# Kernel tuning notes

Hardware: AMD Instinct MI355X
Metric: run time of the kernel (lower is better)

Reference implementation:

```python
"""One inference step of a hybrid streaming encoder trunk (DEPTH layers), run for two request groups that share all weights.

Per layer (pre-RMSNorm, plain residual adds):
  x = x + 1/2 * SwiGLU_1(RMSNorm(x))                      # macaron half-step FFN
  h = RMSNorm(x); p = h @ w_in                            # single combined input projection
      p columns = [v | c_gate | b_gate | (short-conv mixer, D_CONV each)] [u (S5 mixer, D_SSM)] [g_conv | g_ssm (D_MODEL each)]
  y_conv = (b_gate * causal_dwconv3(c_gate * v)) @ w_conv_out          # -> D_MODEL
  y_ssm  = GLU(gelu(Re(C . s_t) + D * u)),  s_t = Abar s_{t-1} + Bbar u_t  # complex-diagonal S5, groups of 16 channels
  x = x + (sigmoid(g_conv) * y_conv + sigmoid(g_ssm) * y_ssm) @ w_o
  x = x + 1/2 * SwiGLU_2(RMSNorm(x))
final RMSNorm.

Inputs:
  x_prompt      (BATCH, SEQ, D_MODEL)          first frames of new streams (no history)
  x_sample      (DEC_BATCH, DEC_SEQ, D_MODEL)  next frames of running streams
  state_conv    (DEPTH, DEC_BATCH, CONV_WIDTH-1, D_CONV)   last 2 short-conv input rows
  state_ssm_re  (DEPTH, DEC_BATCH, N_GROUPS, STATE_DIM)    real part of S5 state
  state_ssm_im  (DEPTH, DEC_BATCH, N_GROUPS, STATE_DIM)    imaginary part of S5 state
  then the weights (leading DEPTH axis except norm_final).
Returns the tuple
  (y_prompt (BATCH, SEQ, D_MODEL), y_sample (DEC_BATCH, DEC_SEQ, D_MODEL),
   conv_prompt (DEPTH, BATCH, 2, D_CONV), ssm_re_prompt (DEPTH, BATCH, N_GROUPS, STATE_DIM), ssm_im_prompt (same),
   conv_sample (DEPTH, DEC_BATCH, 2, D_CONV), ssm_re_sample (DEPTH, DEC_BATCH, N_GROUPS, STATE_DIM), ssm_im_sample (same))
"""
import math
import jax, jax.numpy as jnp
from jax import lax

D_MODEL = 1024
BATCH = 4
SEQ = 4096
DEPTH = 1
DEC_BATCH = 32
DEC_SEQ = 32

D_CONV = 1024
CONV_WIDTH = 3
D_SSM = 1024
GROUP_SIZE = 16
N_GROUPS = D_SSM // GROUP_SIZE
STATE_DIM = 64
D_FF = 2816
N_IN = 3 * D_CONV + D_SSM + 2 * D_MODEL
RMS_EPS = 1e-6
DT_MIN = 1e-3
DT_MAX = 1e-1


def rms_norm(x, g):
    xf = x.astype(jnp.float32)
    y = xf * lax.rsqrt(jnp.mean(xf * xf, axis=-1, keepdims=True) + RMS_EPS)
    return (y * g.astype(jnp.float32)).astype(x.dtype)


def swiglu(h, wg, wu, wd):
    return (jax.nn.silu(h @ wg) * (h @ wu)) @ wd


def short_conv(z, prev, w):
    L = z.shape[1]
    zp = jnp.concatenate([prev.astype(z.dtype), z], axis=1)
    out = w[0] * zp[:, 0:L]
    for k in range(1, CONV_WIDTH):
        out = out + w[k] * zp[:, k:k + L]
    return out, zp[:, L:]


def s5_scan(u, h0, lam_re, lam_im, log_step, b_re, b_im, c_re, c_im, d_skip):
    f32 = jnp.float32
    bsz, L, _ = u.shape
    uf = u.astype(f32)
    ug = uf.reshape(bsz, L, N_GROUPS, GROUP_SIZE)
    lam = lax.complex(lam_re.astype(f32), lam_im.astype(f32))
    step = jnp.exp(log_step.astype(f32))[:, None]
    lam_bar = jnp.exp(lam * step)
    b_bar = ((lam_bar - 1.0) / lam)[..., None] * lax.complex(b_re.astype(f32), b_im.astype(f32))
    bu = lax.complex(jnp.einsum('gpc,blgc->blgp', jnp.real(b_bar), ug),
                     jnp.einsum('gpc,blgc->blgp', jnp.imag(b_bar), ug))
    a = jnp.broadcast_to(lam_bar, bu.shape)

    def combine(left, right):
        a1, b1 = left
        a2, b2 = right
        return a2 * a1, a2 * b1 + b2

    a_cum, h = lax.associative_scan(combine, (a, bu), axis=1)
    if h0 is not None:
        h = h + a_cum * lax.complex(h0[0].astype(f32), h0[1].astype(f32))[:, None]
    c = lax.complex(c_re.astype(f32), c_im.astype(f32))
    y = jnp.real(jnp.einsum('gcp,blgp->blgc', c, h)).reshape(bsz, L, D_SSM)
    y = y + d_skip.astype(f32) * uf
    h_last = h[:, -1]
    return y.astype(u.dtype), jnp.real(h_last).astype(u.dtype), jnp.imag(h_last).astype(u.dtype)


def mixer(h, conv_prev, h0, w_in, w_conv, w_conv_out, lam_re, lam_im, log_step,
          b_re, b_im, c_re, c_im, d_skip, w_glu, w_o):
    proj = h @ w_in
    v, c_gate, b_gate, u, g_conv, g_ssm = jnp.split(
        proj, [D_CONV, 2 * D_CONV, 3 * D_CONV, 3 * D_CONV + D_SSM, 3 * D_CONV + D_SSM + D_MODEL], axis=-1)
    conv_out, conv_state = short_conv(c_gate * v, conv_prev, w_conv)
    y_conv = (b_gate * conv_out) @ w_conv_out
    y_s, s_re, s_im = s5_scan(u, h0, lam_re, lam_im, log_step, b_re, b_im, c_re, c_im, d_skip)
    glu = jax.nn.gelu(y_s) @ w_glu
    y_ssm = glu[..., :D_MODEL] * jax.nn.sigmoid(glu[..., D_MODEL:])
    merged = jax.nn.sigmoid(g_conv) * y_conv + jax.nn.sigmoid(g_ssm) * y_ssm
    return merged @ w_o, conv_state, s_re, s_im


def trunk(x, conv_prev, ssm_re0, ssm_im0, params):
    (norm_ffn1, w_ffn1_gate, w_ffn1_up, w_ffn1_down, norm_mix, w_in, w_conv, w_conv_out,
     ssm_lambda_re, ssm_lambda_im, ssm_log_step, ssm_b_re, ssm_b_im, ssm_c_re, ssm_c_im, ssm_d,
     w_glu, w_o, norm_ffn2, w_ffn2_gate, w_ffn2_up, w_ffn2_down, norm_final) = params
    convs, res, ims = [], [], []
    for l in range(DEPTH):
        x = x + 0.5 * swiglu(rms_norm(x, norm_ffn1[l]), w_ffn1_gate[l], w_ffn1_up[l], w_ffn1_down[l])
        if conv_prev is None:
            prev = jnp.zeros((x.shape[0], CONV_WIDTH - 1, D_CONV), x.dtype)
            h0 = None
        else:
            prev = conv_prev[l]
            h0 = (ssm_re0[l], ssm_im0[l])
        mix, cs, sre, sim = mixer(rms_norm(x, norm_mix[l]), prev, h0, w_in[l], w_conv[l], w_conv_out[l],
                                  ssm_lambda_re[l], ssm_lambda_im[l], ssm_log_step[l], ssm_b_re[l], ssm_b_im[l],
                                  ssm_c_re[l], ssm_c_im[l], ssm_d[l], w_glu[l], w_o[l])
        x = x + mix
        x = x + 0.5 * swiglu(rms_norm(x, norm_ffn2[l]), w_ffn2_gate[l], w_ffn2_up[l], w_ffn2_down[l])
        convs.append(cs)
        res.append(sre)
        ims.append(sim)
    return rms_norm(x, norm_final), jnp.stack(convs), jnp.stack(res), jnp.stack(ims)


def setup_inputs(seed: int = 0) -> dict:
    key = jax.random.key(seed)
    k = jax.random.split(key, 32)
    f32 = jnp.float32

    def nrm(i, shape, scale):
        return jax.random.normal(k[i], shape, f32) * scale

    def gain(i, shape):
        return 1.0 + 0.01 * jax.random.normal(k[i], shape, f32)

    lam_im = jnp.broadcast_to(math.pi * jnp.arange(STATE_DIM, dtype=f32), (DEPTH, N_GROUPS, STATE_DIM))
    return {
        "x_prompt": nrm(0, (BATCH, SEQ, D_MODEL), 1.0),
        "x_sample": nrm(1, (DEC_BATCH, DEC_SEQ, D_MODEL), 1.0),
        "state_conv": nrm(2, (DEPTH, DEC_BATCH, CONV_WIDTH - 1, D_CONV), 1.0),
        "state_ssm_re": nrm(3, (DEPTH, DEC_BATCH, N_GROUPS, STATE_DIM), 0.1),
        "state_ssm_im": nrm(4, (DEPTH, DEC_BATCH, N_GROUPS, STATE_DIM), 0.1),
        "norm_ffn1": gain(5, (DEPTH, D_MODEL)),
        "w_ffn1_gate": nrm(6, (DEPTH, D_MODEL, D_FF), D_MODEL ** -0.5),
        "w_ffn1_up": nrm(7, (DEPTH, D_MODEL, D_FF), D_MODEL ** -0.5),
        "w_ffn1_down": nrm(8, (DEPTH, D_FF, D_MODEL), D_FF ** -0.5),
        "norm_mix": gain(9, (DEPTH, D_MODEL)),
        "w_in": nrm(10, (DEPTH, D_MODEL, N_IN), D_MODEL ** -0.5),
        "w_conv": nrm(11, (DEPTH, CONV_WIDTH, D_CONV), CONV_WIDTH ** -0.5),
        "w_conv_out": nrm(12, (DEPTH, D_CONV, D_MODEL), D_CONV ** -0.5),
        "ssm_lambda_re": -0.5 + nrm(13, (DEPTH, N_GROUPS, STATE_DIM), 0.01),
        "ssm_lambda_im": lam_im + nrm(14, (DEPTH, N_GROUPS, STATE_DIM), 0.01),
        "ssm_log_step": jax.random.uniform(k[15], (DEPTH, N_GROUPS), f32,
                                           minval=math.log(DT_MIN), maxval=math.log(DT_MAX)),
        "ssm_b_re": nrm(16, (DEPTH, N_GROUPS, STATE_DIM, GROUP_SIZE), (2 * GROUP_SIZE) ** -0.5),
        "ssm_b_im": nrm(17, (DEPTH, N_GROUPS, STATE_DIM, GROUP_SIZE), (2 * GROUP_SIZE) ** -0.5),
        "ssm_c_re": nrm(18, (DEPTH, N_GROUPS, GROUP_SIZE, STATE_DIM), STATE_DIM ** -0.5),
        "ssm_c_im": nrm(19, (DEPTH, N_GROUPS, GROUP_SIZE, STATE_DIM), STATE_DIM ** -0.5),
        "ssm_d": nrm(20, (DEPTH, D_SSM), 1.0),
        "w_glu": nrm(21, (DEPTH, D_SSM, 2 * D_MODEL), D_SSM ** -0.5),
        "w_o": nrm(22, (DEPTH, D_MODEL, D_MODEL), D_MODEL ** -0.5),
        "norm_ffn2": gain(23, (DEPTH, D_MODEL)),
        "w_ffn2_gate": nrm(24, (DEPTH, D_MODEL, D_FF), D_MODEL ** -0.5),
        "w_ffn2_up": nrm(25, (DEPTH, D_MODEL, D_FF), D_MODEL ** -0.5),
        "w_ffn2_down": nrm(26, (DEPTH, D_FF, D_MODEL), D_FF ** -0.5),
        "norm_final": gain(27, (D_MODEL,)),
    }


def reference(x_prompt, x_sample, state_conv, state_ssm_re, state_ssm_im,
              norm_ffn1, w_ffn1_gate, w_ffn1_up, w_ffn1_down, norm_mix, w_in, w_conv, w_conv_out,
              ssm_lambda_re, ssm_lambda_im, ssm_log_step, ssm_b_re, ssm_b_im, ssm_c_re, ssm_c_im, ssm_d,
              w_glu, w_o, norm_ffn2, w_ffn2_gate, w_ffn2_up, w_ffn2_down, norm_final):
    params = (norm_ffn1, w_ffn1_gate, w_ffn1_up, w_ffn1_down, norm_mix, w_in, w_conv, w_conv_out,
              ssm_lambda_re, ssm_lambda_im, ssm_log_step, ssm_b_re, ssm_b_im, ssm_c_re, ssm_c_im, ssm_d,
              w_glu, w_o, norm_ffn2, w_ffn2_gate, w_ffn2_up, w_ffn2_down, norm_final)
    y_prompt, conv_p, ssm_re_p, ssm_im_p = trunk(x_prompt, None, None, None, params)
    y_sample, conv_s, ssm_re_s, ssm_im_s = trunk(x_sample, state_conv, state_ssm_re, state_ssm_im, params)
    return (y_prompt, y_sample, conv_p, ssm_re_p, ssm_im_p, conv_s, ssm_re_s, ssm_im_s)
```

## Files before the change

### kernel.hip

```cpp
#include <hip/hip_runtime.h>
#include <cstdio>
#include <cstdint>

#ifndef NSPLIT
#define NSPLIT 8
#endif
#ifndef PG8_SP2
#define PG8_SP2 1
#endif
#ifndef DUP_CONV
#define DUP_CONV 0
#endif
#ifndef MK_N_LAUNCHES
#define MK_N_LAUNCHES 1
#endif

constexpr int MP = 16384, MS = 1024, M = MP + MS;
constexpr int D = 1024, FF = 2816, NIN = 6144, NG = 64, NP = 64;
constexpr int SEQ = 4096, DSEQ = 32, NB = 4, NDB = 32;
constexpr float RMS_EPS = 1e-6f;
constexpr size_t O_Y = 0, O_CONVP = (size_t)M * D, O_SREP = O_CONVP + 8192, O_SIMP = O_SREP + 16384, O_CONVS = O_SIMP + 16384, O_SRES = O_CONVS + 65536, O_SIMS = O_SRES + 131072;

#define GAS __attribute__((address_space(1)))
#define LAS __attribute__((address_space(3)))
// ... 93 lines not shown
__device__ __forceinline__ float rrms_of(const float* ss, int row) { const f32x4 p = *(const f32x4*)(ss + (size_t)row * 4); return rsqrtf(((p[0] + p[1]) + (p[2] + p[3])) * (1.0f / D) + RMS_EPS); }

typedef f32x4 Slice[2][2];
struct EpiSwiGLU {
    static constexpr bool PERM = true, IDEM = true, RSCALE = true, FINAL = false; static constexpr int BATCH = 1;
    bf16_t* H; const float* ss;
    struct In {};
    __device__ __forceinline__ In load(const Unit&, int, int, int, int, int, int) const { return In{}; }
    __device__ __forceinline__ void rows(const Slice& v, const In&, const Unit& u, int ai, int m, int wr, int wc, int fr, int fq, LAS float* scr) const {
        const int rt = ai * HALF + wr * 64 + m * 16 + fr, row = u.pm * BM + rt, col0 = u.pn * HALF + wc * 32 + 8 * fq; const float s = scr[rt], s2 = s * s, sl = -1.4426950409f * s;
        float o[8];
#pragma unroll
        for (int n = 0; n < 2; ++n)
#pragma unroll
            for (int j = 0; j < 4; ++j) { const float gg = v[0][n][j]; o[n * 4 + j] = (gg * v[1][n][j]) * (s2 * __builtin_amdgcn_rcpf(1.0f + __builtin_amdgcn_exp2f(gg * sl))); }
        u32x4 w; w.x = cvt_pk_bf16(o[0], o[1]); w.y = cvt_pk_bf16(o[2], o[3]); w.z = cvt_pk_bf16(o[4], o[5]); w.w = cvt_pk_bf16(o[6], o[7]);
        st16(H + (size_t)row * FF + col0, w);
    }
    __device__ __forceinline__ void finish(const Unit&, LAS unsigned char*, int, int) const {}
};

template <bool BASE_BF16, bool OUT_F32, bool OUT_BF16>
struct EpiResid {
    static constexpr bool PERM = false, IDEM = true, RSCALE = false, FINAL = false; static constexpr int BATCH = BASE_BF16 ? 8 : 4;
    const float* base_p; const float* base_s; const bf16_t* base_b; float* out; bf16_t* xb; float* ss; float alpha;
    struct In { f32x4 b[2][2]; u32x2 w[2][2]; };
    __device__ __forceinline__ In load(const Unit& u, int ai, int m, int wr, int wc, int fr, int fq) const {
        const int row = u.pm * BM + ai * HALF + wr * 64 + m * 16 + fr, col0 = u.pn * BM + wc * 32 + 4 * fq; const size_t off = (size_t)row * D + col0;
        const float* base = (u.pm < MP / BM) ? base_p : (base_s - (size_t)MP * D); In in;
#pragma unroll
        for (int bj = 0; bj < 2; ++bj)
#pragma unroll
            for (int n = 0; n < 2; ++n) {
                if (BASE_BF16) in.w[bj][n] = *(const u32x2*)(base_b + off + bj * HALF + n * 16);
                else in.b[bj][n] = *(const f32x4*)(base + off + bj * HALF + n * 16); }
        return in;
    }
    __device__ __forceinline__ void rows(const Slice& v, const In& in, const Unit& u, int ai, int m, int wr, int wc, int fr, int fq, LAS float* scr) const {
        const int rt = ai * HALF + wr * 64 + m * 16 + fr, row = u.pm * BM + rt, col0 = u.pn * BM + wc * 32 + 4 * fq;
        const size_t off = (size_t)row * D + col0; float sq = 0.f;
#pragma unroll
        for (int bj = 0; bj < 2; ++bj)
#pragma unroll
            for (int n = 0; n < 2; ++n) { f32x4 b; if (BASE_BF16) { const u32x2 w = in.w[bj][n]; b = (f32x4){bf_lo(w.x), bf_hi(w.x), bf_lo(w.y), bf_hi(w.y)}; } else b = in.b[bj][n];
                const f32x4 x = b + alpha * v[bj][n];
                if (OUT_F32) *(f32x4*)(out + off + bj * HALF + n * 16) = x;
                sq += (x[0] * x[0] + x[1] * x[1]) + (x[2] * x[2] + x[3] * x[3]);
                if (OUT_BF16) { u32x2 w; w.x = cvt_pk_bf16(x[0], x[1]); w.y = cvt_pk_bf16(x[2], x[3]); st8(xb + off + bj * HALF + n * 16, w); } }
        sq += __shfl_xor(sq, 16); sq += __shfl_xor(sq, 32);
        if (fq == 0) scr[rt * 4 + wc] = sq;
    }
    __device__ __forceinline__ void finish(const Unit& u, LAS unsigned char* lds, int tid, int sel) const {
        LAS float* scr = (LAS float*)(lds + SCR_OFF);
        asm volatile("s_waitcnt lgkmcnt(0)" ::: "memory"); __builtin_amdgcn_s_barrier(); asm volatile("" ::: "memory");
        if (tid < 256 && (sel < 0 || (((tid >> 7) * 4 + ((tid >> 4) & 3)) == sel))) { const f32x4 p = *(const LAS f32x4*)(scr + tid * 4); ss[(size_t)(u.pm * BM + tid) * 4 + u.pn] = (p[0] + p[1]) + (p[2] + p[3]); }
    }
};

struct EpiMixIn {
    static constexpr bool PERM = true, IDEM = true, RSCALE = true, FINAL = false; static constexpr int BATCH = 1;
    bf16_t *Z, *BG, *U; unsigned char *SG8C, *SG8S; const float* ss; float* dout;
    struct In {};
    __device__ __forceinline__ In load(const Unit&, int, int, int, int, int, int) const { return In{}; }
    __device__ __forceinline__ void rows(const Slice& v, const In&, const Unit& u, int ai, int m, int wr, int wc, int fr, int fq, LAS float* scr) const {
        const int rt = ai * HALF + wr * 64 + m * 16 + fr, row = u.pm * BM + rt; const int pn = u.pn; const float s = scr[rt];
        if (pn < 8) {
            const int col = pn * HALF + wc * 32 + 8 * fq; float o[8];
#pragma unroll
            for (int n = 0; n < 2; ++n)
#pragma unroll
                for (int j = 0; j < 4; ++j) o[n * 4 + j] = (s * v[0][n][j]) * (s * v[1][n][j]);
// ... 43 lines not shown
    static constexpr bool PERM = true, IDEM = true, RSCALE = false, FINAL = false; static constexpr int BATCH = 8;
    const bf16_t* T0; const unsigned char* SG8; bf16_t* MG;
    struct In { u32x4 t; u32x2 g; };
    __device__ __forceinline__ In load(const Unit& u, int ai, int m, int wr, int wc, int fr, int fq) const {
        const int row = u.pm * BM + ai * HALF + wr * 64 + m * 16 + fr, col0 = u.pn * HALF + wc * 32 + 8 * fq; const size_t off = (size_t)row * D + col0;
        In in; in.t = *(const u32x4*)(T0 + off); in.g = *(const u32x2*)(SG8 + off); return in;
    }
    __device__ __forceinline__ void rows(const Slice& v, const In& in, const Unit& u, int ai, int m, int wr, int wc, int fr, int fq, LAS float*) const {
        const int row = u.pm * BM + ai * HALF + wr * 64 + m * 16 + fr, col0 = u.pn * HALF + wc * 32 + 8 * fq; const size_t off = (size_t)row * D + col0;
        const u32x4 t = in.t; const u32x2 g = in.g; float o[8];
        const float tv[8] = {bf_lo(t.x), bf_hi(t.x), bf_lo(t.y), bf_hi(t.y), bf_lo(t.z), bf_hi(t.z), bf_lo(t.w), bf_hi(t.w)};
        const float gv[8] = {unorm8(g.x, 0), unorm8(g.x, 1), unorm8(g.x, 2), unorm8(g.x, 3), unorm8(g.y, 0), unorm8(g.y, 1), unorm8(g.y, 2), unorm8(g.y, 3)};
#pragma unroll
        for (int n = 0; n < 2; ++n)
#pragma unroll
            for (int j = 0; j < 4; ++j) o[n * 4 + j] = tv[n * 4 + j] + gv[n * 4 + j] * v[0][n][j] * sigmoid_f(v[1][n][j]);
        u32x4 w; w.x = cvt_pk_bf16(o[0], o[1]); w.y = cvt_pk_bf16(o[2], o[3]); w.z = cvt_pk_bf16(o[4], o[5]); w.w = cvt_pk_bf16(o[6], o[7]);
        st16(MG + off, w);
    }
    __device__ __forceinline__ void finish(const Unit&, LAS unsigned char*, int, int) const {}
};

struct EpiFinal {
    static constexpr bool PERM = false, IDEM = false, RSCALE = false, FINAL = true;
    const bf16_t* base_b; float* Y; float* xs; unsigned* cnt; unsigned* cnt2; const float* g; float alpha;
    struct In { u32x2 w[2][2]; };
    struct Gv { f32x4 g[2][2]; };
    __device__ __forceinline__ In load(const Unit& u, int ai, int m, int wr, int wc, int fr, int fq) const {
        const int row = u.pm * BM + ai * HALF + wr * 64 + m * 16 + fr, col0 = u.pn * BM + wc * 32 + 4 * fq; const size_t off = (size_t)row * D + col0; In in;
#pragma unroll
        for (int bj = 0; bj < 2; ++bj)
#pragma unroll
            for (int n = 0; n < 2; ++n) in.w[bj][n] = *(const u32x2*)(base_b + off + bj * HALF + n * 16);
        return in;
    }
    __device__ __forceinline__ Gv load_g(const Unit& u, int wc, int fq) const { const int col0 = u.pn * BM + wc * 32 + 4 * fq; Gv r;
#pragma unroll
        for (int bj = 0; bj < 2; ++bj)
#pragma unroll
            for (int n = 0; n < 2; ++n) r.g[bj][n] = *(const f32x4*)(g + col0 + bj * HALF + n * 16);
        return r; }
    __device__ __forceinline__ void pass1(Slice& v, const In& in, const Unit& u, int ai, int m, int wr, int wc, int fr, int fq, LAS float* scr) const {
        const int rt = ai * HALF + wr * 64 + m * 16 + fr; float sq = 0.f;
#pragma unroll
        for (int bj = 0; bj < 2; ++bj)
#pragma unroll
            for (int n = 0; n < 2; ++n) { const u32x2 w = in.w[bj][n]; const f32x4 b = {bf_lo(w.x), bf_hi(w.x), bf_lo(w.y), bf_hi(w.y)};
                const f32x4 x = b + alpha * v[bj][n]; v[bj][n] = x; sq += (x[0] * x[0] + x[1] * x[1]) + (x[2] * x[2] + x[3] * x[3]); }
        sq += __shfl_xor(sq, 16); sq += __shfl_xor(sq, 32);
        if (fq == 0) scr[rt * 4 + wc] = sq;
    }
    __device__ __forceinline__ void exchange(const Unit& u, int sel, LAS unsigned char* lds, int tid) const {
        LAS float* scr = (LAS float*)(lds + SCR_OFF); const int wid = __builtin_amdgcn_readfirstlane(tid >> 6), lane = tid & 63;
        const bool mine = tid < 256 && (sel < 0 || (((tid >> 7) * 4 + ((tid >> 4) & 3)) == sel));
        unsigned* c = sel < 0 ? cnt + 64 * u.pm : cnt2 + 64 * ((u.pm - MP / BM) * 8 + sel);
        asm volatile("s_waitcnt lgkmcnt(0)" ::: "memory"); __builtin_amdgcn_s_barrier(); asm volatile("" ::: "memory");
        if (mine) { const f32x4 p = *(const LAS f32x4*)(scr + tid * 4); __hip_atomic_store((unsigned*)(xs + (size_t)(u.pm * BM + tid) * 4 + u.pn), __float_as_uint((p[0] + p[1]) + (p[2] + p[3])), __ATOMIC_RELAXED, __HIP_MEMORY_SCOPE_AGENT); }
        asm volatile("s_waitcnt vmcnt(0)" ::: "memory");
        if (lane == 0) __hip_atomic_fetch_add(c, 1u, __ATOMIC_RELAXED, __HIP_MEMORY_SCOPE_AGENT);
        if (wid == 0) { unsigned sp = 0; while ((unsigned)__builtin_amdgcn_readfirstlane(__hip_atomic_load(c, __ATOMIC_RELAXED, __HIP_MEMORY_SCOPE_AGENT)) < 32u) { __builtin_amdgcn_s_sleep(2); if (++sp > (1u << 22)) break; }
            __builtin_amdgcn_fence(__ATOMIC_ACQUIRE, "agent"); }
        asm volatile("s_waitcnt vmcnt(0) lgkmcnt(0)" ::: "memory"); __builtin_amdgcn_s_barrier(); asm volatile("" ::: "memory");
        if (mine) { const unsigned* sl = (const unsigned*)(xs + (size_t)(u.pm * BM + tid) * 4); float t = 0.f;
#pragma unroll
            for (int k = 0; k < 4; ++k) t += __uint_as_float(__hip_atomic_load(sl + k, __ATOMIC_RELAXED, __HIP_MEMORY_SCOPE_AGENT));
            scr[1024 + tid] = rsqrtf(t * (1.0f / D) + RMS_EPS); }
        asm volatile("s_waitcnt lgkmcnt(0)" ::: "memory"); __builtin_amdgcn_s_barrier(); asm volatile("" ::: "memory");
    }
    __device__ __forceinline__ void pass2(const Slice& v, const Gv& gv, const Unit& u, int ai, int m, int wr, int wc, int fr, int fq, const LAS float* scr) const {
        const int rt = ai * HALF + wr * 64 + m * 16 + fr, row = u.pm * BM + rt, col0 = u.pn * BM + wc * 32 + 4 * fq; const size_t off = (size_t)row * D + col0; const float s = scr[1024 + rt];
#pragma unroll
        for (int bj = 0; bj < 2; ++bj)
#pragma unroll
            for (int n = 0; n < 2; ++n) *(f32x4*)(Y + off + bj * HALF + n * 16) = v[bj][n] * s * gv.g[bj][n];
    }
};

template <class Epi>
__device__ __forceinline__ void run_epilogue(const Epi& E, const Acc& acc, const Unit& u, int wr, int wc, int fr, int fq, LAS unsigned char* lds, int tid, int par, bool has_next, int next_pm) {
    LAS float* scr = (LAS float*)(lds + SCR_OFF);
    LAS float* tab = scr + 1024 + par * 256;
    f32x4 nx = {1.f, 1.f, 1.f, 1.f};
    if constexpr (Epi::RSCALE) { if (has_next) nx = *(const f32x4*)(E.ss + (size_t)(next_pm * BM + (tid & 255)) * 4); }
    constexpr int NB = Epi::BATCH;
#pragma unroll
    for (int k0 = 0; k0 < 8; k0 += NB) { typename Epi::In in[NB];
#pragma unroll
        for (int k = 0; k < NB; ++k) in[k] = E.load(u, (k0 + k) >> 2, (k0 + k) & 3, wr, wc, fr, fq);
#pragma unroll
        for (int k = 0; k < NB; ++k) { const int ai = (k0 + k) >> 2, m = (k0 + k) & 3;
            const Slice v = {{acc[ai][0][m][0], acc[ai][0][m][1]}, {acc[ai][1][m][0], acc[ai][1][m][1]}}; E.rows(v, in[k], u, ai, m, wr, wc, fr, fq, Epi::RSCALE ? tab : scr); } }
    if (Epi::RSCALE && has_next) scr[1024 + (par ^ 1) * 256 + (tid & 255)] = rsqrtf(((nx[0] + nx[1]) + (nx[2] + nx[3])) * (1.0f / D) + RMS_EPS);
    E.finish(u, lds, tid, -1);
}
__device__ __forceinline__ void store_partial(u32x2* P, int ns, const Acc& acc, const Unit& u, int tid) {
    u32x2* p = P + ((size_t)(u.tidx * ns + u.part) * 32) * 512 + tid;
#pragma unroll
// ... 279 lines not shown
#pragma unroll
    for (int i = 0; i < 16; ++i) v[i] = *(const f32x4*)(W + (size_t)(k0 + 4 * i + q) * N + n0 + 4 * l15);
#pragma unroll
    for (int i = 0; i < 16; ++i) { const int kk = 4 * i + q; const float gsc = gain ? gain[k0 + kk] : 1.0f; LAS float* d = scr + kk * 65 + 4 * l15;
        d[0] = v[i][0] * gsc; d[1] = v[i][1] * gsc; d[2] = v[i][2] * gsc; d[3] = v[i][3] * gsc; }
    LDS_WAIT(); asm volatile("" ::: "memory");
    const int c = lane & 7;
#pragma unroll
    for (int j = 0; j < 8; ++j) { const int n = (lane >> 3) + 8 * j; const LAS float* sp = scr + (8 * c) * 65 + n;
        u32x4 o; o.x = cvt_pk_bf16(sp[0 * 65], sp[1 * 65]); o.y = cvt_pk_bf16(sp[2 * 65], sp[3 * 65]); o.z = cvt_pk_bf16(sp[4 * 65], sp[5 * 65]); o.w = cvt_pk_bf16(sp[6 * 65], sp[7 * 65]);
        *(u32x4*)(WT + (size_t)(drow0 + n) * K + k0 + 8 * c) = o; }
    LDS_WAIT(); asm volatile("" ::: "memory");
}
__device__ __forceinline__ int pair_lo(int n) { return 256 * (n >> 7) + (n & 127); }
__device__ __forceinline__ int pair_hi(int n) { return 256 * (n >> 7) + 128 + (n & 127); }
constexpr int IT_GU = (D / 64) * (FF / 64), IT_DN = (FF / 64) * (D / 64), IT_FFN = 2 * IT_GU + IT_DN;
__device__ __forceinline__ void conv_ffn_item(int r, const float* wg, const float* wu, const float* wd, const float* gain, bf16_t* WGU, bf16_t* WDt, LAS float* scr, int lane) {
    if (r < IT_GU) { const int kb = r / (FF / 64), nb = r % (FF / 64); transpose_item(wg, FF, WGU, D, pair_lo(64 * nb), gain, scr, 64 * kb, 64 * nb, lane); return; } r -= IT_GU;
    if (r < IT_GU) { const int kb = r / (FF / 64), nb = r % (FF / 64); transpose_item(wu, FF, WGU, D, pair_hi(64 * nb), gain, scr, 64 * kb, 64 * nb, lane); return; } r -= IT_GU;
    { const int kb = r / (D / 64), nb = r % (D / 64); transpose_item(wd, D, WDt, FF, 64 * nb, nullptr, scr, 64 * kb, 64 * nb, lane); }
}

constexpr int IT_WIN = (D / 64) * (NIN / 64), IT_CO = (D / 64) * (D / 64), IT_GLU = (D / 64) * (2 * D / 64), IT_O = IT_CO;
constexpr int X3_FFN2 = 1536, X5_FFN2 = 512;
constexpr int ITB_FFN2 = IT_FFN, ITB_WIN = 2 * IT_FFN, ITB_CO = ITB_WIN + IT_WIN, ITB_GLU = ITB_CO + IT_CO, ITB_O = ITB_GLU + IT_GLU, ITB_END = ITB_O + IT_O;
__device__ __forceinline__ void conv_item(const Args& a, LAS float* scr, int it, int lane) {
    unsigned char* ws = a.ws;
    bf16_t* WGU = (bf16_t*)(ws + WS_WGU); bf16_t* WDt = (bf16_t*)(ws + WS_WD); bf16_t* WIN = (bf16_t*)(ws + WS_WIN); bf16_t* WCO = (bf16_t*)(ws + WS_WCO); bf16_t* WGLU = (bf16_t*)(ws + WS_WGLU); bf16_t* WOt = (bf16_t*)(ws + WS_WO);
    bf16_t* WGU1 = (bf16_t*)a.out; bf16_t* WD1 = WGU1 + (size_t)2 * FF * D;
    int r = it;
    if (r < IT_FFN) { conv_ffn_item(r, a.in[6], a.in[7], a.in[8], a.in[5], WGU1, WD1, scr, lane); return; } r -= IT_FFN;
    if (r < IT_FFN) { conv_ffn_item(r, a.in[24], a.in[25], a.in[26], a.in[23], WGU, WDt, scr, lane); return; } r -= IT_FFN;
    if (r < IT_WIN) { const int kb = r / (NIN / 64), nb = r % (NIN / 64), n0 = 64 * nb; const int dr = n0 < 1024 ? pair_lo(n0) : (n0 < 2048 ? pair_hi(n0 - 1024) : n0);
        transpose_item(a.in[10], NIN, WIN, D, dr, a.in[9], scr, 64 * kb, n0, lane); return; } r -= IT_WIN;
    if (r < IT_CO) { const int kb = r / (D / 64), nb = r % (D / 64); transpose_item(a.in[12], D, WCO, D, 64 * nb, nullptr, scr, 64 * kb, 64 * nb, lane); return; } r -= IT_CO;
    if (r < IT_GLU) { const int kb = r / (2 * D / 64), nb = r % (2 * D / 64), n0 = 64 * nb; const int dr = n0 < 1024 ? pair_lo(n0) : pair_hi(n0 - 1024);
        transpose_item(a.in[21], 2 * D, WGLU, D, dr, nullptr, scr, 64 * kb, n0, lane); return; } r -= IT_GLU;
    { const int kb = r / (D / 64), nb = r % (D / 64); transpose_item(a.in[22], D, WOt, D, 64 * nb, nullptr, scr, 64 * kb, 64 * nb, lane); }
}
__device__ __forceinline__ void conv_range(const Args& a, LAS unsigned char* lds, int lo, int hi, int idx, int n, int wave, int lane) {
    LAS float* scr = (LAS float*)(lds + wave * 16896);
    for (int it = lo + idx; it < hi; it += n) conv_item(a, scr, it, lane);
}
__device__ __forceinline__ void conv_range2(const Args& a, LAS unsigned char* lds, int lo1, int hi1, int lo2, int hi2, int idx, int n, int wave, int lane) {
    LAS float* scr = (LAS float*)(lds + wave * 16896); const int n1 = hi1 - lo1, nt = n1 + (hi2 - lo2);
    for (int v = idx; v < nt; v += n) conv_item(a, scr, v < n1 ? lo1 + v : lo2 + (v - n1), lane);
}

typedef float cplx __attribute__((ext_vector_type(2)));
#define CX(a, b) ((cplx){(a), (b)})
__device__ __forceinline__ cplx cmul(cplx a, cplx b) { return CX(a.x * b.x - a.y * b.y, a.x * b.y + a.y * b.x); }
__device__ __forceinline__ cplx cfma(cplx a, cplx b, cplx c) { return CX(fmaf(a.x, b.x, fmaf(-a.y, b.y, c.x)), fmaf(a.x, b.y, fmaf(a.y, b.x, c.y))); }

__device__ __forceinline__ void ssm_tables_job(const Args& a, LAS unsigned char* lds, int g, int part, int tid) {
    LAS cplx* pw = (LAS cplx*)lds;
    LAS cplx* bb = pw + 17 * 64;
    LAS cplx* cc = bb + 64 * 16;
    LAS float* kt = (LAS float*)(cc + 16 * 64);
    const float* lam_re = a.in[13] + g * NP; const float* lam_im = a.in[14] + g * NP; const float stepv = expf(a.in[15][g]);
    const float* b_re = a.in[16] + (size_t)g * NP * 16; const float* b_im = a.in[17] + (size_t)g * NP * 16;
    const float* c_re = a.in[18] + (size_t)g * 16 * NP; const float* c_im = a.in[19] + (size_t)g * 16 * NP; const float* dsk = a.in[20] + g * 16;
    unsigned char* ws = a.ws;
    for (int idx = tid; idx < 17 * 64; idx += 512) { const int tau = idx >> 6, p = idx & 63;
        const float zr = (float)tau * stepv * lam_re[p]; const double zt = (double)tau * (double)stepv * (double)lam_im[p] * 0.15915494309189535;
        const float rt = (float)(zt - rint(zt));
        const float mag = __builtin_amdgcn_exp2f(zr * 1.4426950409f); pw[idx] = CX(mag * __builtin_amdgcn_cosf(rt), mag * __builtin_amdgcn_sinf(rt)); }
    for (int idx = tid; idx < 64 * 16; idx += 512) { const int p = idx >> 4;
        const float lr = lam_re[p], li = lam_im[p], zr = stepv * lr; const double zt = (double)stepv * (double)li * 0.15915494309189535; const float rt = (float)(zt - rint(zt));
        const float ex1 = zr * (1.0f + zr * (0.5f + zr * (0.16666667f + zr * (0.041666668f + zr * 0.0083333338f))));
// ... 200 lines not shown
        for (int m0 = gw; m0 < M; m0 += 4 * NGW) {
            f32x4 v[4][4]; int mr[4];
#pragma unroll
            for (int r = 0; r < 4; ++r) { const int m = m0 + r * NGW; mr[r] = m < M ? m : m0; const float* xr = (mr[r] < MP) ? a.in[0] + (size_t)mr[r] * D : a.in[1] + (size_t)(mr[r] - MP) * D;
#pragma unroll
                for (int j = 0; j < 4; ++j) v[r][j] = ((const f32x4*)xr)[lane + 64 * j]; }
#pragma unroll
            for (int r = 0; r < 4; ++r) { if (r > 0 && m0 + r * NGW >= M) break; float sq = 0.f;
#pragma unroll
                for (int j = 0; j < 4; ++j) sq += (v[r][j][0] * v[r][j][0] + v[r][j][1] * v[r][j][1]) + (v[r][j][2] * v[r][j][2] + v[r][j][3] * v[r][j][3]);
                sq = wave_sum(sq);
#pragma unroll
                for (int j = 0; j < 4; ++j) { u32x2 w; w.x = cvt_pk_bf16(v[r][j][0], v[r][j][1]); w.y = cvt_pk_bf16(v[r][j][2], v[r][j][3]); ((u32x2*)(XA + (size_t)mr[r] * D))[lane + 64 * j] = w; }
                if (lane == 0) *(f32x4*)(ss0 + (size_t)mr[r] * 4) = (f32x4){sq, 0.f, 0.f, 0.f}; }
        }
        __syncthreads();
        if (!tables_first) for (int job = vcu; job < NG * 4; job += G) ssm_tables_job(a, lds, job >> 2, job & 3, tid);
    }
    SEAM(0);
    if (IN(1)) REP(1) { pg8::Gemm g{XA, WGU1, M, 2 * FF, D, 2 * D, 32}; pg8::StaticOrder S; S.init(M, 2 * FF, D, G, bx, 1); pg8::EpiSwiGLU E{HB, ss0}; pg8::gemm_phase<false>(lds, g, S, E, nullptr, nullptr);
        if (S.r > 0 && bx >= S.r) { const int nw = (G - S.r) * 8; conv_range(a, lds, 2 * IT_GU, IT_FFN, (bx - S.r) * 8 + wave, nw, wave, lane); __syncthreads(); } }
    SEAM(1);
    if (IN(2)) REP(2) { pg8::Gemm g{HB, WD1, M, D, FF, 2 * FF, 32}; pg8::StaticOrder S; S.init(M, D, FF, G, bx, NSPLIT); pg8::EpiResid<true, false, true> E{nullptr, nullptr, XA, nullptr, XA, ss1, 0.5f};   pg8::gemm_phase<true>(lds, g, S, E, PD2, (unsigned*)(ws + WS_CTL) + CW_CNT + 0 * 2048);
        { const int nt_ = S.ns > 1 ? S.r * S.ns : 0; if (bx >= nt_ && nt_ < G) { const int nw = (G - nt_) * 8; conv_range(a, lds, ITB_WIN, ITB_CO, (bx - nt_) * 8 + wave, nw, wave, lane); __syncthreads(); } } }
    SEAM(2);
    if (IN(3)) { pg8::Gemm g{XA, WIN, M, NIN, D, 2 * D, 32}; pg8::ZFirstOrder S; unsigned* zdone = (unsigned*)(ws + WS_CTL) + CW_ZF; S.init(G, bx, zdone);
        pg8::EpiMixIn E{R0, R1, R2, (unsigned char*)R3, (unsigned char*)R4, ss1, a.out};
        pg8::gemm_phase<false>(lds, g, S, E, nullptr, nullptr);
        const int ntot = S.nA + S.nB, rlast = ntot - ((ntot - 1) / G) * G;
        const bool all_conv = (rlast == G);
        if (all_conv || bx >= rlast) {
            if (tid == 0) { unsigned sp = 0; while (__hip_atomic_load(zdone, __ATOMIC_RELAXED, __HIP_MEMORY_SCOPE_AGENT) < (unsigned)S.publishers()) { __builtin_amdgcn_s_sleep(2); if (++sp > (1u << 22)) break; }
                __builtin_amdgcn_fence(__ATOMIC_ACQUIRE, "agent"); asm volatile("s_waitcnt vmcnt(0)" ::: "memory"); }
            __syncthreads();
            const int cw = all_conv ? bx : bx - rlast, ncw = all_conv ? G : G - rlast, nruns = ncw * 4;
            const float* wc = a.in[11]; const float* cstate = a.in[2]; const bf16_t* Z = R0; bf16_t* BG = R1;
            const int run = cw * 4 + (tid >> 7), c0 = (tid & 127) * 8;
            const int r0 = (int)(((long)run * M) / nruns), r1 = (int)(((long)(run + 1) * M) / nruns);
            const f32x8 w0 = ld_f32x8(wc + c0), w1 = ld_f32x8(wc + D + c0), w2 = ld_f32x8(wc + 2 * D + c0); f32x8 z1 = (f32x8)(0.f), z2 = (f32x8)(0.f);
            { const bool st = (r0 < MP) ? ((r0 & 4095) == 0) : (((r0 - MP) & 31) == 0);
              if (!st) { const bool st1 = (r0 < MP) ? (((r0 - 1) & 4095) == 0) : (((r0 - 1 - MP) & 31) == 0);
                  z1 = bf8_to_f32(*(const u32x4*)(Z + (size_t)(r0 - 1) * D + c0));
                  if (!st1) z2 = bf8_to_f32(*(const u32x4*)(Z + (size_t)(r0 - 2) * D + c0));
                  else if (r0 - 1 >= MP) { const int sq = (r0 - 1 - MP) >> 5; z2 = ld_f32x8(cstate + ((size_t)sq * 2 + 1) * D + c0); } } }
            int r = r0;
            for (; r + 9 <= r1; r += 9) { int rr = r; asm volatile("" : "+v"(rr)); conv_rows<9>(cstate, Z, BG, BG, rr, c0, w0, w1, w2, z1, z2); }
            for (; r + 4 <= r1; r += 4) { int rr = r; asm volatile("" : "+v"(rr)); conv_rows<4>(cstate, Z, BG, BG, rr, c0, w0, w1, w2, z1, z2); }
            for (; r < r1; ++r) { int rr = r; asm volatile("" : "+v"(rr)); conv_rows<1>(cstate, Z, BG, BG, rr, c0, w0, w1, w2, z1, z2); }
            conv_range2(a, lds, ITB_CO, ITB_END, ITB_FFN2, ITB_FFN2 + X3_FFN2, cw * 8 + wave, ncw * 8, wave, lane); __syncthreads();
        }
    }
    SEAM(3);

    if (IN(5)) { pg8::Gemm g{R1, WCO, M, D, D, 2 * D, 32}; pg8::StaticOrder S; S.init(M, D, D, G, bx, NSPLIT); pg8::EpiConvOut E{(const unsigned char*)R3, R0}; pg8::gemm_phase<true>(lds, g, S, E, PDO, (unsigned*)(ws + WS_CTL) + CW_CNT + 1 * 2048);
        { const int ntail = S.ns > 1 ? S.r * S.ns : 0;
          for (int item = vcu; item < NB * NG; item += G) { const int g = item & 63, seq = item >> 6; SsmFrags F; ssm_item_begin(a, lds, g, seq * SEQ, F, tid);
              for (int t = 0; t < 4; ++t) ssm_tile<false>(a, lds, g, seq * SEQ + t * 1024, t, t == 0, t == 3, seq, F, t < 3, tid, R2 + ((size_t)g * M + seq * SEQ + t * 1024) * 16); }
          const int nfree = G - ntail;
          for (int j = (bx >= ntail ? bx - ntail : bx + nfree); j < NG; j += G) { SsmFrags F; ssm_item_begin(a, lds, j, MP, F, tid); ssm_tile<true>(a, lds, j, MP, 0, true, true, 0, F, false, tid, R2 + ((size_t)j * M + MP) * 16); }
          if (nfree > NG && bx >= ntail + NG) { __syncthreads(); conv_range(a, lds, ITB_FFN2 + X3_FFN2, ITB_FFN2 + X3_FFN2 + X5_FFN2, (bx - ntail - NG) * 8 + wave, (nfree - NG) * 8, wave, lane); __syncthreads(); }
        }
    }
    SEAM(5);
    if (IN(6)) REP(6) { pg8::Gemm g{R2, WGLU, M, 2 * D, D, 32, 32u * M}; pg8::StaticOrder S; S.init(M, 2 * D, D, G, bx, NSPLIT); pg8::EpiGlu E{R0, (const unsigned char*)R4, R0}; pg8::gemm_phase<true>(lds, g, S, E, PDO, (unsigned*)(ws + WS_CTL) + CW_CNT + 2 * 2048); }
    SEAM(6);
    if (IN(7)) { pg8::Gemm g{R0, WOt, M, D, D, 2 * D, 32}; pg8::StaticOrder S; S.init(M, D, D, G, bx, NSPLIT); pg8::EpiResid<true, false, true> E{nullptr, nullptr, XA, nullptr, R4, ss2, 1.0f}; pg8::gemm_phase<true>(lds, g, S, E, PDO, (unsigned*)(ws + WS_CTL) + CW_CNT + 3 * 2048);
        { const int nt_ = S.ns > 1 ? S.r * S.ns : 0; if (bx >= nt_ && nt_ < G) { const int x5 = (G - nt_ > NG) ? X5_FFN2 : 0; conv_range(a, lds, ITB_FFN2 + X3_FFN2 + x5, ITB_WIN, (bx - nt_) * 8 + wave, (G - nt_) * 8, wave, lane); __syncthreads(); } } }
    SEAM(7);
    if (IN(8)) REP(8) { pg8::Gemm g{R4, WGU, M, 2 * FF, D, 2 * D, 32}; pg8::StaticOrder S; S.init(M, 2 * FF, D, G, bx, 1); pg8::EpiSwiGLU E{HB, ss2}; pg8::gemm_phase<false>(lds, g, S, E, nullptr, nullptr); }
    SEAM(8);
    const bool fuse_final = (G == 256);
    if (IN(9)) { pg8::Gemm g{HB, WDt, M, D, FF, 2 * FF, 32}; pg8::StaticOrder S;
        if (fuse_final && S.init_tailpanels(M, D, FF, G, bx, MS / 256)) {
            unsigned* fc = (unsigned*)(ws + WS_CTL) + CW_FIN;
            pg8::EpiFinal E{R4, Y, ss3, fc, fc + 64 * (M / 256), a.in[27], 0.5f}; pg8::gemm_phase<true>(lds, g, S, E, PD9, (unsigned*)(ws + WS_CTL) + CW_CNT + 4 * 2048);
        }
    }
    SEAM(9);
#undef IN
#undef SEAM
}

extern "C" void kernel_launch(void* const* d_in, const int* in_sizes, int n_in, void* d_out, int out_size, void* d_ws, size_t ws_size, hipStream_t stream) {
    static int grid = 0;
    if (grid == 0) {
        if (n_in != 28 || ws_size < WS_END) { fprintf(stderr, "kernel_launch: unexpected inputs (n_in %d, ws %zu, need %zu)\n", n_in, ws_size, (size_t)WS_END); grid = -1; return; }
        int dev = 0, cus = 0;
        if (hipGetDevice(&dev) != hipSuccess || hipDeviceGetAttribute(&cus, hipDeviceAttributeMultiprocessorCount, dev) != hipSuccess) { grid = -1; return; }
        if (hipFuncSetAttribute((const void*)mk_fwd, hipFuncAttributeMaxDynamicSharedMemorySize, LDS_BYTES) != hipSuccess) { fprintf(stderr, "kernel_launch: hipFuncSetAttribute failed\n"); grid = -1; return; }
        int per_cu = 0;
// ... 17 lines not shown
```

Before: 1.024 ms.

## Permute residual epilogue columns for 16-byte stores and reschedule weight conversion work

The residual and final epilogues switch to a permuted column mapping (PERM=true), so each lane handles 8 contiguous columns. That lets the code use 16-byte bf16 loads and stores instead of pairs of 8-byte ones. Separately, the weight transpose/convert work items are redistributed: all mixer weight conversions now go into the idle blocks of phase 2. The FFN2 conversions move entirely to phase 7, and the filler work in phases 3 and 5 is removed. This simplifies the scheduling, but the idle blocks in phase 2 and phase 7 may now carry longer tails.

```diff
diff --git a/kernel.hip b/kernel.hip
--- a/kernel.hip
+++ b/kernel.hip
@@ -139,31 +139,28 @@
 
 template <bool BASE_BF16, bool OUT_F32, bool OUT_BF16>
 struct EpiResid {
-    static constexpr bool PERM = false, IDEM = true, RSCALE = false, FINAL = false; static constexpr int BATCH = BASE_BF16 ? 8 : 4;
+    static constexpr bool PERM = true, IDEM = true, RSCALE = false, FINAL = false; static constexpr int BATCH = 4;
     const float* base_p; const float* base_s; const bf16_t* base_b; float* out; bf16_t* xb; float* ss; float alpha;
-    struct In { f32x4 b[2][2]; u32x2 w[2][2]; };
+    struct In { f32x4 b[2][2]; u32x4 w[2]; };
     __device__ __forceinline__ In load(const Unit& u, int ai, int m, int wr, int wc, int fr, int fq) const {
-        const int row = u.pm * BM + ai * HALF + wr * 64 + m * 16 + fr, col0 = u.pn * BM + wc * 32 + 4 * fq; const size_t off = (size_t)row * D + col0;
+        const int row = u.pm * BM + ai * HALF + wr * 64 + m * 16 + fr, col0 = u.pn * BM + wc * 32 + 8 * fq; const size_t off = (size_t)row * D + col0;
         const float* base = (u.pm < MP / BM) ? base_p : (base_s - (size_t)MP * D); In in;
 #pragma unroll
-        for (int bj = 0; bj < 2; ++bj)
-#pragma unroll
-            for (int n = 0; n < 2; ++n) {
-                if (BASE_BF16) in.w[bj][n] = *(const u32x2*)(base_b + off + bj * HALF + n * 16);
-                else in.b[bj][n] = *(const f32x4*)(base + off + bj * HALF + n * 16); }
+        for (int bj = 0; bj < 2; ++bj) {
+            if (BASE_BF16) in.w[bj] = *(const u32x4*)(base_b + off + bj * HALF);
+            else { in.b[bj][0] = *(const f32x4*)(base + off + bj * HALF); in.b[bj][1] = *(const f32x4*)(base + off + bj * HALF + 4); } }
         return in;
     }
     __device__ __forceinline__ void rows(const Slice& v, const In& in, const Unit& u, int ai, int m, int wr, int wc, int fr, int fq, LAS float* scr) const {
-        const int rt = ai * HALF + wr * 64 + m * 16 + fr, row = u.pm * BM + rt, col0 = u.pn * BM + wc * 32 + 4 * fq;
+        const int rt = ai * HALF + wr * 64 + m * 16 + fr, row = u.pm * BM + rt, col0 = u.pn * BM + wc * 32 + 8 * fq;
         const size_t off = (size_t)row * D + col0; float sq = 0.f;
 #pragma unroll
-        for (int bj = 0; bj < 2; ++bj)
-#pragma unroll
-            for (int n = 0; n < 2; ++n) { f32x4 b; if (BASE_BF16) { const u32x2 w = in.w[bj][n]; b = (f32x4){bf_lo(w.x), bf_hi(w.x), bf_lo(w.y), bf_hi(w.y)}; } else b = in.b[bj][n];
-                const f32x4 x = b + alpha * v[bj][n];
-                if (OUT_F32) *(f32x4*)(out + off + bj * HALF + n * 16) = x;
-                sq += (x[0] * x[0] + x[1] * x[1]) + (x[2] * x[2] + x[3] * x[3]);
-                if (OUT_BF16) { u32x2 w; w.x = cvt_pk_bf16(x[0], x[1]); w.y = cvt_pk_bf16(x[2], x[3]); st8(xb + off + bj * HALF + n * 16, w); } }
+        for (int bj = 0; bj < 2; ++bj) { f32x4 b0, b1;
+            if (BASE_BF16) { const u32x4 w = in.w[bj]; b0 = (f32x4){bf_lo(w.x), bf_hi(w.x), bf_lo(w.y), bf_hi(w.y)}; b1 = (f32x4){bf_lo(w.z), bf_hi(w.z), bf_lo(w.w), bf_hi(w.w)}; } else { b0 = in.b[bj][0]; b1 = in.b[bj][1]; }
+            const f32x4 x0 = b0 + alpha * v[bj][0], x1 = b1 + alpha * v[bj][1];
+            if (OUT_F32) { *(f32x4*)(out + off + bj * HALF) = x0; *(f32x4*)(out + off + bj * HALF + 4) = x1; }
+            sq += ((x0[0] * x0[0] + x0[1] * x0[1]) + (x0[2] * x0[2] + x0[3] * x0[3])) + ((x1[0] * x1[0] + x1[1] * x1[1]) + (x1[2] * x1[2] + x1[3] * x1[3]));
+            if (OUT_BF16) { u32x4 w; w.x = cvt_pk_bf16(x0[0], x0[1]); w.y = cvt_pk_bf16(x0[2], x0[3]); w.z = cvt_pk_bf16(x1[0], x1[1]); w.w = cvt_pk_bf16(x1[2], x1[3]); st16(xb + off + bj * HALF, w); } }
         sq += __shfl_xor(sq, 16); sq += __shfl_xor(sq, 32);
         if (fq == 0) scr[rt * 4 + wc] = sq;
     }
@@ -253,31 +250,29 @@
 };
 
 struct EpiFinal {
-    static constexpr bool PERM = false, IDEM = false, RSCALE = false, FINAL = true;
+    static constexpr bool PERM = true, IDEM = false, RSCALE = false, FINAL = true;
     const bf16_t* base_b; float* Y; float* xs; unsigned* cnt; unsigned* cnt2; const float* g; float alpha;
-    struct In { u32x2 w[2][2]; };
+    struct In { u32x4 w[2]; };
     struct Gv { f32x4 g[2][2]; };
     __device__ __forceinline__ In load(const Unit& u, int ai, int m, int wr, int wc, int fr, int fq) const {
-        const int row = u.pm * BM + ai * HALF + wr * 64 + m * 16 + fr, col0 = u.pn * BM + wc * 32 + 4 * fq; const size_t off = (size_t)row * D + col0; In in;
+        const int row = u.pm * BM + ai * HALF + wr * 64 + m * 16 + fr, col0 = u.pn * BM + wc * 32 + 8 * fq; const size_t off = (size_t)row * D + col0; In in;
+#pragma unroll
+        for (int bj = 0; bj < 2; ++bj) in.w[bj] = *(const u32x4*)(base_b + off + bj * HALF);
+        return in;
+    }
+    __device__ __forceinline__ Gv load_g(const Unit& u, int wc, int fq) const { const int col0 = u.pn * BM + wc * 32 + 8 * fq; Gv r;
 #pragma unroll
         for (int bj = 0; bj < 2; ++bj)
 #pragma unroll
-            for (int n = 0; n < 2; ++n) in.w[bj][n] = *(const u32x2*)(base_b + off + bj * HALF + n * 16);
-        return in;
-    }
-    __device__ __forceinline__ Gv load_g(const Unit& u, int wc, int fq) const { const int col0 = u.pn * BM + wc * 32 + 4 * fq; Gv r;
-#pragma unroll
-        for (int bj = 0; bj < 2; ++bj)
-#pragma unroll
-            for (int n = 0; n < 2; ++n) r.g[bj][n] = *(const f32x4*)(g + col0 + bj * HALF + n * 16);
+            for (int n = 0; n < 2; ++n) r.g[bj][n] = *(const f32x4*)(g + col0 + bj * HALF + n * 4);
         return r; }
     __device__ __forceinline__ void pass1(Slice& v, const In& in, const Unit& u, int ai, int m, int wr, int wc, int fr, int fq, LAS float* scr) const {
         const int rt = ai * HALF + wr * 64 + m * 16 + fr; float sq = 0.f;
 #pragma unroll
-        for (int bj = 0; bj < 2; ++bj)
-#pragma unroll
-            for (int n = 0; n < 2; ++n) { const u32x2 w = in.w[bj][n]; const f32x4 b = {bf_lo(w.x), bf_hi(w.x), bf_lo(w.y), bf_hi(w.y)};
-                const f32x4 x = b + alpha * v[bj][n]; v[bj][n] = x; sq += (x[0] * x[0] + x[1] * x[1]) + (x[2] * x[2] + x[3] * x[3]); }
+        for (int bj = 0; bj < 2; ++bj) { const u32x4 w = in.w[bj];
+#pragma unroll
+            for (int n = 0; n < 2; ++n) { const unsigned w0 = n ? w.z : w.x, w1 = n ? w.w : w.y; const f32x4 b = {bf_lo(w0), bf_hi(w0), bf_lo(w1), bf_hi(w1)};
+                const f32x4 x = b + alpha * v[bj][n]; v[bj][n] = x; sq += (x[0] * x[0] + x[1] * x[1]) + (x[2] * x[2] + x[3] * x[3]); } }
         sq += __shfl_xor(sq, 16); sq += __shfl_xor(sq, 32);
         if (fq == 0) scr[rt * 4 + wc] = sq;
     }
@@ -299,11 +294,11 @@
         asm volatile("s_waitcnt lgkmcnt(0)" ::: "memory"); __builtin_amdgcn_s_barrier(); asm volatile("" ::: "memory");
     }
     __device__ __forceinline__ void pass2(const Slice& v, const Gv& gv, const Unit& u, int ai, int m, int wr, int wc, int fr, int fq, const LAS float* scr) const {
-        const int rt = ai * HALF + wr * 64 + m * 16 + fr, row = u.pm * BM + rt, col0 = u.pn * BM + wc * 32 + 4 * fq; const size_t off = (size_t)row * D + col0; const float s = scr[1024 + rt];
+        const int rt = ai * HALF + wr * 64 + m * 16 + fr, row = u.pm * BM + rt, col0 = u.pn * BM + wc * 32 + 8 * fq; const size_t off = (size_t)row * D + col0; const float s = scr[1024 + rt];
 #pragma unroll
         for (int bj = 0; bj < 2; ++bj)
 #pragma unroll
-            for (int n = 0; n < 2; ++n) *(f32x4*)(Y + off + bj * HALF + n * 16) = v[bj][n] * s * gv.g[bj][n];
+            for (int n = 0; n < 2; ++n) *(f32x4*)(Y + off + bj * HALF + n * 4) = v[bj][n] * s * gv.g[bj][n];
     }
 };
 
@@ -629,29 +624,22 @@
 }
 
 constexpr int IT_WIN = (D / 64) * (NIN / 64), IT_CO = (D / 64) * (D / 64), IT_GLU = (D / 64) * (2 * D / 64), IT_O = IT_CO;
-constexpr int X3_FFN2 = 1536, X5_FFN2 = 512;
 constexpr int ITB_FFN2 = IT_FFN, ITB_WIN = 2 * IT_FFN, ITB_CO = ITB_WIN + IT_WIN, ITB_GLU = ITB_CO + IT_CO, ITB_O = ITB_GLU + IT_GLU, ITB_END = ITB_O + IT_O;
-__device__ __forceinline__ void conv_item(const Args& a, LAS float* scr, int it, int lane) {
-    unsigned char* ws = a.ws;
+__device__ __forceinline__ void conv_range(const Args& a, LAS unsigned char* lds, int lo, int hi, int idx, int n, int wave, int lane) {
+    unsigned char* ws = a.ws; LAS float* scr = (LAS float*)(lds + wave * 16896);
     bf16_t* WGU = (bf16_t*)(ws + WS_WGU); bf16_t* WDt = (bf16_t*)(ws + WS_WD); bf16_t* WIN = (bf16_t*)(ws + WS_WIN); bf16_t* WCO = (bf16_t*)(ws + WS_WCO); bf16_t* WGLU = (bf16_t*)(ws + WS_WGLU); bf16_t* WOt = (bf16_t*)(ws + WS_WO);
     bf16_t* WGU1 = (bf16_t*)a.out; bf16_t* WD1 = WGU1 + (size_t)2 * FF * D;
-    int r = it;
-    if (r < IT_FFN) { conv_ffn_item(r, a.in[6], a.in[7], a.in[8], a.in[5], WGU1, WD1, scr, lane); return; } r -= IT_FFN;
-    if (r < IT_FFN) { conv_ffn_item(r, a.in[24], a.in[25], a.in[26], a.in[23], WGU, WDt, scr, lane); return; } r -= IT_FFN;
-    if (r < IT_WIN) { const int kb = r / (NIN / 64), nb = r % (NIN / 64), n0 = 64 * nb; const int dr = n0 < 1024 ? pair_lo(n0) : (n0 < 2048 ? pair_hi(n0 - 1024) : n0);
-        transpose_item(a.in[10], NIN, WIN, D, dr, a.in[9], scr, 64 * kb, n0, lane); return; } r -= IT_WIN;
-    if (r < IT_CO) { const int kb = r / (D / 64), nb = r % (D / 64); transpose_item(a.in[12], D, WCO, D, 64 * nb, nullptr, scr, 64 * kb, 64 * nb, lane); return; } r -= IT_CO;
-    if (r < IT_GLU) { const int kb = r / (2 * D / 64), nb = r % (2 * D / 64), n0 = 64 * nb; const int dr = n0 < 1024 ? pair_lo(n0) : pair_hi(n0 - 1024);
-        transpose_item(a.in[21], 2 * D, WGLU, D, dr, nullptr, scr, 64 * kb, n0, lane); return; } r -= IT_GLU;
-    { const int kb = r / (D / 64), nb = r % (D / 64); transpose_item(a.in[22], D, WOt, D, 64 * nb, nullptr, scr, 64 * kb, 64 * nb, lane); }
-}
-__device__ __forceinline__ void conv_range(const Args& a, LAS unsigned char* lds, int lo, int hi, int idx, int n, int wave, int lane) {
-    LAS float* scr = (LAS float*)(lds + wave * 16896);
-    for (int it = lo + idx; it < hi; it += n) conv_item(a, scr, it, lane);
-}
-__device__ __forceinline__ void conv_range2(const Args& a, LAS unsigned char* lds, int lo1, int hi1, int lo2, int hi2, int idx, int n, int wave, int lane) {
-    LAS float* scr = (LAS float*)(lds + wave * 16896); const int n1 = hi1 - lo1, nt = n1 + (hi2 - lo2);
-    for (int v = idx; v < nt; v += n) conv_item(a, scr, v < n1 ? lo1 + v : lo2 + (v - n1), lane);
+    for (int it = lo + idx; it < hi; it += n) {
+        int r = it;
+        if (r < IT_FFN) { conv_ffn_item(r, a.in[6], a.in[7], a.in[8], a.in[5], WGU1, WD1, scr, lane); continue; } r -= IT_FFN;
+        if (r < IT_FFN) { conv_ffn_item(r, a.in[24], a.in[25], a.in[26], a.in[23], WGU, WDt, scr, lane); continue; } r -= IT_FFN;
+        if (r < IT_WIN) { const int kb = r / (NIN / 64), nb = r % (NIN / 64), n0 = 64 * nb; const int dr = n0 < 1024 ? pair_lo(n0) : (n0 < 2048 ? pair_hi(n0 - 1024) : n0);
+            transpose_item(a.in[10], NIN, WIN, D, dr, a.in[9], scr, 64 * kb, n0, lane); continue; } r -= IT_WIN;
+        if (r < IT_CO) { const int kb = r / (D / 64), nb = r % (D / 64); transpose_item(a.in[12], D, WCO, D, 64 * nb, nullptr, scr, 64 * kb, 64 * nb, lane); continue; } r -= IT_CO;
+        if (r < IT_GLU) { const int kb = r / (2 * D / 64), nb = r % (2 * D / 64), n0 = 64 * nb; const int dr = n0 < 1024 ? pair_lo(n0) : pair_hi(n0 - 1024);
+            transpose_item(a.in[21], 2 * D, WGLU, D, dr, nullptr, scr, 64 * kb, n0, lane); continue; } r -= IT_GLU;
+        { const int kb = r / (D / 64), nb = r % (D / 64); transpose_item(a.in[22], D, WOt, D, 64 * nb, nullptr, scr, 64 * kb, 64 * nb, lane); }
+    }
 }
 
 typedef float cplx __attribute__((ext_vector_type(2)));
@@ -898,7 +886,7 @@
         if (S.r > 0 && bx >= S.r) { const int nw = (G - S.r) * 8; conv_range(a, lds, 2 * IT_GU, IT_FFN, (bx - S.r) * 8 + wave, nw, wave, lane); __syncthreads(); } }
     SEAM(1);
     if (IN(2)) REP(2) { pg8::Gemm g{HB, WD1, M, D, FF, 2 * FF, 32}; pg8::StaticOrder S; S.init(M, D, FF, G, bx, NSPLIT); pg8::EpiResid<true, false, true> E{nullptr, nullptr, XA, nullptr, XA, ss1, 0.5f};   pg8::gemm_phase<true>(lds, g, S, E, PD2, (unsigned*)(ws + WS_CTL) + CW_CNT + 0 * 2048);
-        { const int nt_ = S.ns > 1 ? S.r * S.ns : 0; if (bx >= nt_ && nt_ < G) { const int nw = (G - nt_) * 8; conv_range(a, lds, ITB_WIN, ITB_CO, (bx - nt_) * 8 + wave, nw, wave, lane); __syncthreads(); } } }
+        { const int nt_ = S.ns > 1 ? S.r * S.ns : 0; if (bx >= nt_ && nt_ < G) { const int nw = (G - nt_) * 8; conv_range(a, lds, ITB_WIN, ITB_END, (bx - nt_) * 8 + wave, nw, wave, lane); __syncthreads(); } } }
     SEAM(2);
     if (IN(3)) { pg8::Gemm g{XA, WIN, M, NIN, D, 2 * D, 32}; pg8::ZFirstOrder S; unsigned* zdone = (unsigned*)(ws + WS_CTL) + CW_ZF; S.init(G, bx, zdone);
         pg8::EpiMixIn E{R0, R1, R2, (unsigned char*)R3, (unsigned char*)R4, ss1, a.out};
@@ -923,7 +911,6 @@
             for (; r + 9 <= r1; r += 9) { int rr = r; asm volatile("" : "+v"(rr)); conv_rows<9>(cstate, Z, BG, BG, rr, c0, w0, w1, w2, z1, z2); }
             for (; r + 4 <= r1; r += 4) { int rr = r; asm volatile("" : "+v"(rr)); conv_rows<4>(cstate, Z, BG, BG, rr, c0, w0, w1, w2, z1, z2); }
             for (; r < r1; ++r) { int rr = r; asm volatile("" : "+v"(rr)); conv_rows<1>(cstate, Z, BG, BG, rr, c0, w0, w1, w2, z1, z2); }
-            conv_range2(a, lds, ITB_CO, ITB_END, ITB_FFN2, ITB_FFN2 + X3_FFN2, cw * 8 + wave, ncw * 8, wave, lane); __syncthreads();
         }
     }
     SEAM(3);
@@ -934,14 +921,13 @@
               for (int t = 0; t < 4; ++t) ssm_tile<false>(a, lds, g, seq * SEQ + t * 1024, t, t == 0, t == 3, seq, F, t < 3, tid, R2 + ((size_t)g * M + seq * SEQ + t * 1024) * 16); }
           const int nfree = G - ntail;
           for (int j = (bx >= ntail ? bx - ntail : bx + nfree); j < NG; j += G) { SsmFrags F; ssm_item_begin(a, lds, j, MP, F, tid); ssm_tile<true>(a, lds, j, MP, 0, true, true, 0, F, false, tid, R2 + ((size_t)j * M + MP) * 16); }
-          if (nfree > NG && bx >= ntail + NG) { __syncthreads(); conv_range(a, lds, ITB_FFN2 + X3_FFN2, ITB_FFN2 + X3_FFN2 + X5_FFN2, (bx - ntail - NG) * 8 + wave, (nfree - NG) * 8, wave, lane); __syncthreads(); }
         }
     }
     SEAM(5);
     if (IN(6)) REP(6) { pg8::Gemm g{R2, WGLU, M, 2 * D, D, 32, 32u * M}; pg8::StaticOrder S; S.init(M, 2 * D, D, G, bx, NSPLIT); pg8::EpiGlu E{R0, (const unsigned char*)R4, R0}; pg8::gemm_phase<true>(lds, g, S, E, PDO, (unsigned*)(ws + WS_CTL) + CW_CNT + 2 * 2048); }
     SEAM(6);
     if (IN(7)) { pg8::Gemm g{R0, WOt, M, D, D, 2 * D, 32}; pg8::StaticOrder S; S.init(M, D, D, G, bx, NSPLIT); pg8::EpiResid<true, false, true> E{nullptr, nullptr, XA, nullptr, R4, ss2, 1.0f}; pg8::gemm_phase<true>(lds, g, S, E, PDO, (unsigned*)(ws + WS_CTL) + CW_CNT + 3 * 2048);
-        { const int nt_ = S.ns > 1 ? S.r * S.ns : 0; if (bx >= nt_ && nt_ < G) { const int x5 = (G - nt_ > NG) ? X5_FFN2 : 0; conv_range(a, lds, ITB_FFN2 + X3_FFN2 + x5, ITB_WIN, (bx - nt_) * 8 + wave, (G - nt_) * 8, wave, lane); __syncthreads(); } } }
+        { const int nt_ = S.ns > 1 ? S.r * S.ns : 0; if (bx >= nt_ && nt_ < G) { conv_range(a, lds, ITB_FFN2, ITB_WIN, (bx - nt_) * 8 + wave, (G - nt_) * 8, wave, lane); __syncthreads(); } } }
     SEAM(7);
     if (IN(8)) REP(8) { pg8::Gemm g{R4, WGU, M, 2 * FF, D, 2 * D, 32}; pg8::StaticOrder S; S.init(M, 2 * FF, D, G, bx, 1); pg8::EpiSwiGLU E{HB, ss2}; pg8::gemm_phase<false>(lds, g, S, E, nullptr, nullptr); }
     SEAM(8);
```

New measurement: 1.0000 ms. 1.02x faster.
